# Performance work log

Measured on AMD Instinct MI355X. Metric: run time of the kernel, lower is better.

## Reference

```python
import math
import jax
import jax.numpy as jnp
from jax import lax

D_MODEL = 1024
BATCH = 16
SEQ = 2048
DEPTH = 4

HEAD_DIM = 64
N_GROUPS = 4
MIX_WIDTH = D_MODEL
GROUP_WIDTH = MIX_WIDTH // N_GROUPS
GROUP_HEADS = GROUP_WIDTH // HEAD_DIM
D_FF = 256 * ((8 * D_MODEL // 3 + 255) // 256)
PLE_DIM = 256
ROPE_THETA = 10000.0
EPS = 1e-6
NEG_INF = -1e30

GRID_W = 64
NA_HEADS = GROUP_HEADS
NA_ROWS = 8
NA_COLS = 16
SWA_HEADS = GROUP_HEADS
SWA_KV_HEADS = GROUP_HEADS // 2
SWA_GROUP = SWA_HEADS // SWA_KV_HEADS
SWA_HALF = 128
SWA_BLOCK = 128
DIL_HEADS = GROUP_HEADS
DIL_PATTERNS = ((128, 1), (512, 4), (2048, 16))
DIL_BLOCK = 64
MLA_HEADS = GROUP_HEADS
MLA_Q_LORA = D_MODEL // 4
MLA_KV_LORA = D_MODEL // 8
MLA_NOPE = HEAD_DIM
MLA_ROPE = HEAD_DIM // 2
MLA_V = GROUP_WIDTH // MLA_HEADS
DENSE_BLOCK = 128

NA_IN = 3 * NA_HEADS * HEAD_DIM
SWA_IN = (SWA_HEADS + 2 * SWA_KV_HEADS) * HEAD_DIM
DIL_IN = 3 * DIL_HEADS * HEAD_DIM
MLA_IN = MLA_Q_LORA + MLA_KV_LORA + MLA_ROPE
IN_COLS = NA_IN + SWA_IN + DIL_IN + MLA_IN
IN_SPLITS = (NA_IN, NA_IN + SWA_IN, NA_IN + SWA_IN + DIL_IN)


def rms_norm(x, g):
    xf = x.astype(jnp.float32)
    y = xf * lax.rsqrt(jnp.mean(xf * xf, axis=-1, keepdims=True) + EPS)
    return (y * g.astype(jnp.float32)).astype(x.dtype)


def rope(x, pos):
    half = x.shape[-1] // 2
    inv_freq = ROPE_THETA ** (-jnp.arange(half, dtype=jnp.float32) / half)
    ang = pos.astype(jnp.float32)[:, None] * inv_freq[None, :]
    cos, sin = jnp.cos(ang), jnp.sin(ang)
    xf = x.astype(jnp.float32)
    x1, x2 = xf[..., :half], xf[..., half:]
    return jnp.concatenate([x1 * cos - x2 * sin, x2 * cos + x1 * sin], axis=-1).astype(x.dtype)


def swiglu(u, w_gate, w_up, w_down):
    return (jax.nn.silu(u @ w_gate) * (u @ w_up)) @ w_down


def split_heads(t, n):
    b, s, _ = t.shape
    return t.reshape(b, s, n, -1).transpose(0, 2, 1, 3)


def merge_heads(t):
    b, h, s, d = t.shape
    return t.transpose(0, 2, 1, 3).reshape(b, s, h * d)


def band_attention_stats(q, k, v, half_width, block, scale):
    L = q.shape[-2]
    qb_len = math.gcd(L, block)
    nb = L // qb_len
    kw = qb_len + 2 * half_width
    pad = [(0, 0)] * (k.ndim - 2) + [(half_width, half_width), (0, 0)]
    kp = jnp.pad(k, pad)
    vp = jnp.pad(v, pad)
    starts = jnp.arange(nb) * qb_len
    idx = starts[:, None] + jnp.arange(kw)[None, :]
    kb = jnp.take(kp, idx, axis=-2)
    vb = jnp.take(vp, idx, axis=-2)
    qb = q.reshape(q.shape[:-2] + (nb, qb_len, q.shape[-1]))
    s = jnp.einsum("...gnqd,...nkd->...gnqk", qb, kb).astype(jnp.float32) * scale
    qpos = starts[:, None, None] + jnp.arange(qb_len)[None, :, None]
    kpos = starts[:, None, None] - half_width + jnp.arange(kw)[None, None, :]
    valid = (jnp.abs(kpos - qpos) <= half_width) & (kpos >= 0) & (kpos < L)
    s = jnp.where(valid, s, NEG_INF)
    m = jnp.max(s, axis=-1)
    p = jnp.exp(s - m[..., None])
    l = jnp.sum(p, axis=-1)
    o = jnp.einsum("...gnqk,...nkd->...gnqd", p, vb)
    lead = q.shape[:-2]
    return (m.reshape(lead + (L,)), l.reshape(lead + (L,)), o.reshape(lead + (L, o.shape[-1])))


def neighbourhood_attention(q, k, v, bias_table):
    b, h, t, dh = q.shape
    rows = t // GRID_W
    kr = min(NA_ROWS, rows)
    n_cb = GRID_W // NA_COLS
    kc = 2 * NA_COLS
    r = jnp.arange(rows)
    key_row = jnp.clip(r - kr // 2, 0, rows - kr)[:, None] + jnp.arange(kr)[None, :]
    c0 = jnp.arange(n_cb) * NA_COLS
    key_col = jnp.clip(c0 - NA_COLS // 2, 0, GRID_W - kc)[:, None] + jnp.arange(kc)[None, :]
    key_idx = (key_row[:, None, :, None] * GRID_W + key_col[None, :, None, :]).reshape(rows, n_cb, kr * kc)
    kb = jnp.take(k, key_idx, axis=2)
    vb = jnp.take(v, key_idx, axis=2)
    qb = q.reshape(b, h, rows, n_cb, NA_COLS, dh)
    s = jnp.einsum("bhrcqd,bhrckd->bhrcqk", qb, kb).astype(jnp.float32) * dh ** -0.5
    q_col = c0[:, None] + jnp.arange(NA_COLS)[None, :]
    win_start = jnp.clip(q_col - NA_COLS // 2, 0, GRID_W - NA_COLS)
    kcol = key_col[:, None, None, :]
    ws = win_start[:, :, None, None]
    valid = (kcol >= ws) & (kcol < ws + NA_COLS)
    valid = jnp.broadcast_to(valid, (n_cb, NA_COLS, kr, kc)).reshape(n_cb, NA_COLS, kr * kc)
    d_row = (key_row - r[:, None] + NA_ROWS - 1)[:, None, None, :, None]
    d_col = (jnp.clip(kcol - q_col[:, :, None, None], 1 - NA_COLS, NA_COLS - 1) + NA_COLS - 1)[None]
    bias = bias_table[:, d_row, d_col].reshape(h, rows, n_cb, NA_COLS, kr * kc)
    s = jnp.where(valid, s + bias.astype(jnp.float32), NEG_INF)
    p = jax.nn.softmax(s, axis=-1)
    o = jnp.einsum("bhrcqk,bhrckd->bhrcqd", p.astype(v.dtype), vb)
    return o.reshape(b, h, t, dh)


def na_mixer(z, bias_table):
    q, k, v = jnp.split(z, 3, axis=-1)
    o = neighbourhood_attention(split_heads(q, NA_HEADS), split_heads(k, NA_HEADS),
                                split_heads(v, NA_HEADS), bias_table)
    return merge_heads(o)


def swa_mixer(z, sink, pos):
    b, t, _ = z.shape
    q, k, v = jnp.split(z, [SWA_HEADS * HEAD_DIM, (SWA_HEADS + SWA_KV_HEADS) * HEAD_DIM], axis=-1)
    q = rope(split_heads(q, SWA_HEADS), pos).reshape(b, SWA_KV_HEADS, SWA_GROUP, t, HEAD_DIM)
    k = rope(split_heads(k, SWA_KV_HEADS), pos)
    v = split_heads(v, SWA_KV_HEADS)
    m, l, o = band_attention_stats(q, k, v, SWA_HALF, SWA_BLOCK, HEAD_DIM ** -0.5)
    sk = sink.reshape(SWA_KV_HEADS, SWA_GROUP)[:, :, None].astype(jnp.float32)
    m2 = jnp.maximum(m, sk)
    a = jnp.exp(m - m2)
    o = o * (a / (l * a + jnp.exp(sk - m2)))[..., None]
    return merge_heads(o.reshape(b, SWA_HEADS, t, HEAD_DIM).astype(z.dtype))


def to_residue(x, dil):
    t, d = x.shape[-2], x.shape[-1]
    return jnp.swapaxes(x.reshape(x.shape[:-2] + (t // dil, dil, d)), -3, -2)


def from_residue(x):
    y = jnp.swapaxes(x, -3, -2)
    return y.reshape(y.shape[:-3] + (y.shape[-3] * y.shape[-2], y.shape[-1]))


def dil_mixer(z, pos):
    b, t, _ = z.shape
    q, k, v = jnp.split(z, 3, axis=-1)
    q = rope(split_heads(q, DIL_HEADS), pos)
    k = rope(split_heads(k, DIL_HEADS), pos)
    v = split_heads(v, DIL_HEADS)
    ms, ls, os_ = [], [], []
    for window, dil in DIL_PATTERNS:
        steps = window // 2 // dil
        m, l, o = band_attention_stats(to_residue(q, dil)[..., None, :, :], to_residue(k, dil),
                                       to_residue(v, dil), steps, DIL_BLOCK, HEAD_DIM ** -0.5)
        ms.append(from_residue(m[..., 0, :, None])[..., 0])
        ls.append(from_residue(l[..., 0, :, None])[..., 0])
        os_.append(from_residue(o[..., 0, :, :]))
    m_all = jnp.stack(ms)
    w = jnp.exp(m_all - jnp.max(m_all, axis=0))
    den = jnp.sum(jnp.stack(ls) * w, axis=0)
    num = jnp.sum(jnp.stack(os_) * w[..., None], axis=0)
    return merge_heads((num / den[..., None]).astype(z.dtype))


def dense_block_attention(q, k, v, scale):
    b, h, t, dk = q.shape
    qb_len = math.gcd(t, DENSE_BLOCK)
    qb = q.reshape(b, h, t // qb_len, qb_len, dk).transpose(2, 0, 1, 3, 4)

    def one_block(q_blk):
        s = jnp.einsum("bhqd,bhkd->bhqk", q_blk, k).astype(jnp.float32) * scale
        p = jax.nn.softmax(s, axis=-1)
        return jnp.einsum("bhqk,bhkd->bhqd", p.astype(v.dtype), v)

    o = lax.map(one_block, qb)
    return o.transpose(1, 2, 0, 3, 4).reshape(b, h, t, v.shape[-1])


def mla_mixer(z, q_norm, w_uq, kv_norm, w_ukv, pos):
    b, t, _ = z.shape
    cq, ckv, kpe = jnp.split(z, [MLA_Q_LORA, MLA_Q_LORA + MLA_KV_LORA], axis=-1)
    qf = (rms_norm(cq, q_norm) @ w_uq).reshape(b, t, MLA_HEADS, MLA_NOPE + MLA_ROPE).transpose(0, 2, 1, 3)
    q = jnp.concatenate([qf[..., :MLA_NOPE], rope(qf[..., MLA_NOPE:], pos)], axis=-1)
    kv = (rms_norm(ckv, kv_norm) @ w_ukv).reshape(b, t, MLA_HEADS, MLA_NOPE + MLA_V).transpose(0, 2, 1, 3)
    k_pe = rope(kpe, pos)[:, None]
    k = jnp.concatenate([kv[..., :MLA_NOPE], jnp.broadcast_to(k_pe, (b, MLA_HEADS, t, MLA_ROPE))], axis=-1)
    v = kv[..., MLA_NOPE:]
    o = dense_block_attention(q, k, v, (MLA_NOPE + MLA_ROPE) ** -0.5)
    return merge_heads(o)


def setup_inputs(seed: int = 0) -> dict:
    key = jax.random.key(seed)
    ks = jax.random.split(key, 26)
    f32 = jnp.float32

    def w(k, shape, fan_in):
        return jax.random.normal(k, shape, f32) * (fan_in ** -0.5)

    def g(k, shape):
        return 1.0 + 0.02 * jax.random.normal(k, shape, f32)

    L = DEPTH
    return {
        "x": jax.random.normal(ks[0], (BATCH, SEQ, D_MODEL), f32),
        "p": jax.random.normal(ks[1], (DEPTH, BATCH, SEQ, PLE_DIM), f32),
        "ffn1_norm": g(ks[2], (L, D_MODEL)),
        "ffn1_w_gate": w(ks[3], (L, D_MODEL, D_FF), D_MODEL),
        "ffn1_w_up": w(ks[4], (L, D_MODEL, D_FF), D_MODEL),
        "ffn1_w_down": w(ks[5], (L, D_FF, D_MODEL), D_FF),
        "mix_norm": g(ks[6], (L, D_MODEL)),
        "w_in": w(ks[7], (L, D_MODEL, IN_COLS), D_MODEL),
        "na_bias": 0.1 * jax.random.normal(ks[8], (L, NA_HEADS, 2 * NA_ROWS - 1, 2 * NA_COLS - 1), f32),
        "swa_sink": 0.5 * jax.random.normal(ks[9], (L, SWA_HEADS), f32),
        "mla_q_norm": g(ks[10], (L, MLA_Q_LORA)),
        "mla_w_uq": w(ks[11], (L, MLA_Q_LORA, MLA_HEADS * (MLA_NOPE + MLA_ROPE)), MLA_Q_LORA),
        "mla_kv_norm": g(ks[12], (L, MLA_KV_LORA)),
        "mla_w_ukv": w(ks[13], (L, MLA_KV_LORA, MLA_HEADS * (MLA_NOPE + MLA_V)), MLA_KV_LORA),
        "group_norm": g(ks[14], (L, N_GROUPS, GROUP_WIDTH)),
        "w_out": w(ks[15], (L, MIX_WIDTH, D_MODEL), MIX_WIDTH),
        "ffn2_norm": g(ks[16], (L, D_MODEL)),
        "ffn2_w_gate": w(ks[17], (L, D_MODEL, D_FF), D_MODEL),
        "ffn2_w_up": w(ks[18], (L, D_MODEL, D_FF), D_MODEL),
        "ffn2_w_down": w(ks[19], (L, D_FF, D_MODEL), D_FF),
        "ple_norm": g(ks[20], (L, D_MODEL)),
        "ple_w_gate": w(ks[21], (L, D_MODEL, D_MODEL), D_MODEL),
        "ple_w_proj": w(ks[22], (L, PLE_DIM, D_MODEL), PLE_DIM),
        "final_norm": g(ks[23], (D_MODEL,)),
    }


def reference(x, p, ffn1_norm, ffn1_w_gate, ffn1_w_up, ffn1_w_down, mix_norm, w_in, na_bias,
              swa_sink, mla_q_norm, mla_w_uq, mla_kv_norm, mla_w_ukv, group_norm, w_out,
              ffn2_norm, ffn2_w_gate, ffn2_w_up, ffn2_w_down, ple_norm, ple_w_gate, ple_w_proj,
              final_norm):
    t = x.shape[1]
    pos = jnp.arange(t, dtype=jnp.int32)
# ... rest of the reference not shown
```

## Files before the change

kernel.hip:

```cpp
#include <hip/hip_runtime.h>
#include <hip/hip_cooperative_groups.h>
#include <cstdio>
#include <cstdint>
namespace cg = cooperative_groups;

#ifndef MULTI_LAUNCH
#define MULTI_LAUNCH 0
#endif

#ifndef DUPM
#define DUPM 0
#endif
#ifndef PRO_PARTS
#define PRO_PARTS 7
#endif
#ifndef PHM
#define PHM 0xffff
#endif
#define PH_ON(b) (((PHM) >> (b)) & 1)
#define LAS __attribute__((address_space(3)))
typedef unsigned short bf16_t;
typedef short bf16x8 __attribute__((ext_vector_type(8)));
typedef float f32x4 __attribute__((ext_vector_type(4)));
typedef float f32x16 __attribute__((ext_vector_type(16)));
// ... 450 lines not shown
        default: { const int h = c >> 7, e = c & 127; return e < 64 ? 64 * h + e : 256 + 64 * h + (e - 64); }
    }
}
__device__ __forceinline__ void tr_item(const float* W, int K, int N, const float* gain, bf16_t* dst, int mapid, int item, LAS float* s, int wv) {
    const int tid = ltid(wv);
    const int ncb = (N + 255) >> 8, kb = item / ncb, cb = item % ncb, k0 = kb * 64, c0 = cb * 256;
#pragma unroll
    for (int i = 0; i < 8; ++i) {
        const int kk = i * 8 + (tid >> 6), col = (tid & 63) * 4;
        f32x4 v = (f32x4){0.f, 0.f, 0.f, 0.f};
        if (c0 + col < N) v = *(const f32x4*)(W + (size_t)(k0 + kk) * N + c0 + col);
        if (gain) v *= gain[k0 + kk];
        *(LAS f32x4*)(s + kk * 260 + col) = v;
    }
    __syncthreads();
    const int cc = tid & 255, kh = tid >> 8, c = c0 + cc;
    if (c < N) {
        const int drow = maprow(mapid, c);
        bf16_t* o = dst + (size_t)drow * K + k0 + kh * 32;
#pragma unroll
        for (int q = 0; q < 4; ++q) {
            const LAS float* sp = s + (kh * 32 + q * 8) * 260 + cc;
            u32x4 w; w.x = cvt_pk_bf16(sp[0], sp[260]); w.y = cvt_pk_bf16(sp[2 * 260], sp[3 * 260]); w.z = cvt_pk_bf16(sp[4 * 260], sp[5 * 260]); w.w = cvt_pk_bf16(sp[6 * 260], sp[7 * 260]);
            *(u32x4*)(o + q * 8) = w;
        }
    }
    __syncthreads();
}

struct Args { const float* in[24]; float* out; unsigned char* ws; int ph_lo, ph_hi, coop, pad; };
typedef const __attribute__((address_space(4))) Args* KA;
__device__ __forceinline__ KA kargs() { KA p = (KA)__builtin_amdgcn_kernarg_segment_ptr(); asm volatile("" : "+s"(p)); return p; }

__device__ __forceinline__ void zero_rows(bf16_t* base, int row0, int nrows, int K, int gt, int ngt) {
    const size_t n16 = (size_t)nrows * K / 8; u32x4* p = (u32x4*)(base + (size_t)row0 * K);
    for (size_t i = gt; i < n16; i += ngt) p[i] = (u32x4){0u, 0u, 0u, 0u};
}

__device__ __forceinline__ void prologue(KA a, LAS unsigned char* lds, int wv) {
    LAS float* s = (LAS float*)lds;
    const int G = lgrid(), bid = lbid(), tid = ltid(wv);
    bf16_t* Wbase = (bf16_t*)(a->ws + OFF_W);
#if PRO_PARTS & 1
    constexpr int I_FFN = 16 * 11, I_DN = 44 * 4, I_IN = 16 * 10, I_UQ = 4 * 2, I_UKV = 2 * 2, I_O = 16 * 4, I_PP = 4 * 4;
    constexpr int I_LAYER = 4 * I_FFN + 2 * I_DN + I_IN + I_UQ + I_UKV + 2 * I_O + I_PP;
    for (int it = bid; it < I_LAYER * DEPTH; it += G) {
        const int l = it / I_LAYER; int r = it % I_LAYER;
        int sel = 0;
        if (r >= I_FFN) { r -= I_FFN; sel = 1;
        if (r >= I_FFN) { r -= I_FFN; sel = 2;
        if (r >= I_DN) { r -= I_DN; sel = 3;
        if (r >= I_IN) { r -= I_IN; sel = 4;
        if (r >= I_UQ) { r -= I_UQ; sel = 5;
        if (r >= I_UKV) { r -= I_UKV; sel = 6;
        if (r >= I_O) { r -= I_O; sel = 7;
        if (r >= I_FFN) { r -= I_FFN; sel = 8;
        if (r >= I_FFN) { r -= I_FFN; sel = 9;
        if (r >= I_DN) { r -= I_DN; sel = 10;
        if (r >= I_O) { r -= I_O; sel = 11; } } } } } } } } } } }
        const float* W0; const float* g0 = nullptr; int K, N, mapid; size_t doff;
        switch (sel) {
            case 0: W0 = a->in[3]; g0 = a->in[2]; K = D; N = FF; doff = WL_GU1; mapid = 1; break;
            case 1: W0 = a->in[4]; g0 = a->in[2]; K = D; N = FF; doff = WL_GU1; mapid = 2; break;
            case 2: W0 = a->in[5]; K = FF; N = D; doff = WL_D1; mapid = 0; break;
            case 3: W0 = a->in[7]; g0 = a->in[6]; K = D; N = 2464; doff = WL_IN; mapid = 3; break;
            case 4: W0 = a->in[11]; g0 = a->in[10]; K = 256; N = 384; doff = WL_UQ; mapid = 4; break;
            case 5: W0 = a->in[13]; g0 = a->in[12]; K = 128; N = 512; doff = WL_UKV; mapid = 5; break;
            case 6: W0 = a->in[15]; g0 = a->in[14]; K = D; N = D; doff = WL_O; mapid = 0; break;
            case 7: W0 = a->in[17]; g0 = a->in[16]; K = D; N = FF; doff = WL_GU2; mapid = 1; break;
            case 8: W0 = a->in[18]; g0 = a->in[16]; K = D; N = FF; doff = WL_GU2; mapid = 2; break;
            case 9: W0 = a->in[19]; K = FF; N = D; doff = WL_D2; mapid = 0; break;
            case 10: W0 = a->in[21]; g0 = a->in[20]; K = D; N = D; doff = WL_PG; mapid = 0; break;
            default: W0 = a->in[22]; K = PLE; N = D; doff = WL_PP; mapid = 0; break;
        }
        const float* W = W0 + (size_t)l * K * N;
        const float* gain = g0 ? g0 + (size_t)l * K : nullptr;
        tr_item(W, K, N, gain, Wbase + (size_t)l * WL_SIZE + doff, mapid, r, s, wv);
    }
#endif
    const int gt = bid * 512 + tid, ngt = G * 512;
    for (int l = 0; l < DEPTH; ++l) {
        bf16_t* WL = Wbase + (size_t)l * WL_SIZE;
        zero_rows(WL + WL_IN, 896, 128, D, gt, ngt); zero_rows(WL + WL_IN, 1952, 96, D, gt, ngt); zero_rows(WL + WL_IN, 2048 + 640, 128, D, gt, ngt);
        zero_rows(WL + WL_UQ, 384, 128, 256, gt, ngt);
    }
#if PRO_PARTS & 2
    float* cs64 = (float*)(a->ws + OFF_CS64); float* cs32 = (float*)(a->ws + OFF_CS32);
    for (int i = gt; i < T * 32; i += ngt) {
        const int pos = i >> 5, j = i & 31;
        const float inv = __builtin_amdgcn_exp2f(-(float)j * (13.287712379549449f / 32.0f)); const float ang = (float)pos * inv;
        const float rev = ang * 0.15915494309189535f, fr_ = rev - floorf(rev);
        float* p = cs64 + ((size_t)pos * 8 + (j >> 2)) * 8 + (j & 3);
        p[0] = __builtin_amdgcn_cosf(fr_); p[4] = __builtin_amdgcn_sinf(fr_);
    }
    for (int i = gt; i < T * 16; i += ngt) {
        const int pos = i >> 4, j = i & 15;
        const float inv = __builtin_amdgcn_exp2f(-(float)j * (13.287712379549449f / 16.0f)); const float ang = (float)pos * inv;
        const float rev = ang * 0.15915494309189535f, fr_ = rev - floorf(rev);
        float* p = cs32 + ((size_t)pos * 4 + (j >> 2)) * 8 + (j & 3);
        p[0] = __builtin_amdgcn_cosf(fr_); p[4] = __builtin_amdgcn_sinf(fr_);
    }
#endif
#if PRO_PARTS & 4
    const int lane = tid & 63, gw = bid * 8 + (tid >> 6), ngw = G * 8;
    bf16_t* xb = (bf16_t*)(a->ws + OFF_XBA); float* ss = (float*)(a->ws + OFF_SSA);
    for (int row = gw; row < M; row += ngw) {
        const f32x4* xr = (const f32x4*)(a->in[0] + (size_t)row * D) + lane; f32x4* orow = (f32x4*)(a->out + (size_t)row * D) + lane;
        float sq = 0.f;
#pragma unroll
        for (int j = 0; j < 4; ++j) {
            const f32x4 v = xr[64 * j]; orow[64 * j] = v; sq += dot4(v);
            u32x2 w; w.x = cvt_pk_bf16(v.x, v.y); w.y = cvt_pk_bf16(v.z, v.w);
            *(u32x2*)(xb + (size_t)row * D + 256 * j + lane * 4) = w;
        }
#pragma unroll
        for (int o = 1; o < 64; o <<= 1) sq += __shfl_xor(sq, o);
        if (lane < 16) ss[(size_t)row * 16 + lane] = lane == 0 ? sq : 0.f;
    }
#endif
}

__device__ __forceinline__ void convert_p(KA a, int layer, int wv) {
    const f32x4* src = (const f32x4*)(a->in[1] + (size_t)layer * M * PLE); u32x2* dst = (u32x2*)(a->ws + OFF_VT);
    const size_t n = (size_t)M * PLE / 4;
    const int tid_ = ltid(wv), bid_ = lbid(), G_ = lgrid();
    for (size_t i = (size_t)bid_ * 512 + tid_; i < n; i += (size_t)G_ * 512) {
        const f32x4 v = src[i]; u32x2 w; w.x = cvt_pk_bf16(v.x, v.y); w.y = cvt_pk_bf16(v.z, v.w); dst[i] = w;
    }
}

__device__ __forceinline__ void final_norm(KA a, int wv) {
    const int tid_ = ltid(wv); const int lane = tid_ & 63, gw = lbid() * 8 + (tid_ >> 6), ngw = lgrid() * 8;
    const float* ss = (const float*)(a->ws + OFF_SSA);
    f32x4 g[4];
#pragma unroll
    for (int j = 0; j < 4; ++j) g[j] = ((const f32x4*)a->in[23])[64 * j + lane];
    for (int row = gw; row < M; row += ngw) {
        const float r = rs16(ss, row);
        f32x4* orow = (f32x4*)(a->out + (size_t)row * D) + lane;
#pragma unroll
        for (int j = 0; j < 4; ++j) orow[64 * j] = orow[64 * j] * r * g[j];
    }
}

struct AttnP { const unsigned char* ws; const float* nab; const float* sink; };

template <int MODE>
__device__ __forceinline__ void attn_unit(const AttnP& P0, int unit, LAS float* xch, const LAS float* nabl, int wv) {
    const unsigned char* ws = P0.ws; asm volatile("" : "+s"(ws));
    constexpr int NS = MODE == 0 ? 6 : 4;
    const int lane = vlane(), w = wv, qs = w >> 2, h = w & 3, ql = lane & 31, hh = lane >> 5;
    const int lane16 = lane * 16;
    const int b = unit >> 5, rem = unit & 31;
    int qt, T0 = 0, rr = 0;
    if (MODE == 1) { T0 = 512 * (rem >> 3); rr = 2 * (rem & 7) + qs; qt = T0 + rr + 16 * ql; }
    else qt = 64 * rem + 32 * qs + ql;
    const size_t tokbase = (size_t)b * T;
    const bf16_t* qrow; int khead, group;
    if (MODE == 0) { qrow = (const bf16_t*)(ws + OFF_QM) + (tokbase + qt) * QLD + 96 * h; khead = 18 + h; group = 3; }
    else if (MODE == 1) { qrow = (const bf16_t*)(ws + OFF_ZQ) + (tokbase + qt) * ZQLD + 512 + 64 * h; khead = 6 + h; group = 2; }
    else if (MODE == 2) { qrow = (const bf16_t*)(ws + OFF_ZQ) + (tokbase + qt) * ZQLD + 64 * h; khead = h; group = 0; }
    else { qrow = (const bf16_t*)(ws + OFF_ZQ) + (tokbase + qt) * ZQLD + 256 + 64 * h; khead = 4 + (h >> 1); group = 1; }
    const unsigned char* kfb = ws + OFF_KF + (size_t)b * 64 * 4096 + lane16;
    const unsigned char* vfb = ws + OFF_VT + (size_t)b * 64 * 4096 + lane16;
    const unsigned char* kpe = ws + OFF_KPE + (size_t)b * 64 * 2048 + lane16;
    bf16x8 qf[NS];
#pragma unroll
    for (int s = 0; s < NS; ++s) qf[s] = *(const bf16x8*)(qrow + 16 * s + 8 * hh);
    const float sc = (MODE == 0 ? 0.10206207261596577f : 0.125f) * LOG2E;
    f32x16 o0, o1;
#pragma unroll
    for (int e = 0; e < 16; ++e) { o0[e] = 0.f; o1[e] = 0.f; }
    float mrun = -1e20f, lrun = 0.f;
    if (MODE == 3) { mrun = P0.sink[h] * LOG2E; lrun = hh == 0 ? 1.f : 0.f; }
    const int qrow_g = qt >> 6, qcol = qt & 63;
    const int nseg = MODE == 1 ? 3 : 1;
    for (int seg = 0; seg < nseg; ++seg) {
        int ntile, kb0, kstr, vb0, win, hd = khead;
        if (MODE == 0) { ntile = 64; kb0 = 0; kstr = 1; vb0 = 0; win = 1 << 20; }
        else if (MODE == 2) { ntile = 16; kb0 = 0; kstr = 1; vb0 = 0; win = 0; }
        else if (MODE == 3) { ntile = 9; kb0 = 64 * rem + 32 * qs - 128; kstr = 1; vb0 = kb0; win = 128; }
        else {
            if (seg == 0) { ntile = 20; kb0 = T0 - 64; kstr = 1; vb0 = kb0; win = 64; }
            else if (seg == 1) { ntile = 8; const int us = (T0 >> 2) - 64, r4 = rr & 3; kb0 = 4 * us + r4; kstr = 4; vb0 = r4 * 512 + us; win = 256; hd = khead + 4; }
            else { ntile = 5; const int nst = (T0 >> 4) - 64; kb0 = 16 * nst + rr; kstr = 16; vb0 = rr * 128 + nst; win = 1024; hd = khead + 8; }
        }
        const unsigned char* kfh = kfb + (size_t)hd * HEADB; const unsigned char* vfh = vfb + (size_t)hd * HEADB;
        for (int tau = 0; tau < ntile; ++tau) {
            int kb, vb;
            if (MODE == 2) { const int r0 = min(max(qrow_g - 4, 0), 24); kb = 64 * (r0 + (tau >> 1)) + 32 * (tau & 1); vb = kb; }
            else { kb = kb0 + 32 * kstr * tau; vb = vb0 + 32 * tau; }
            if (MODE == 1 || MODE == 3) { if (kb < 0 || kb >= T) continue; }
            const int ptile = vb >> 5;
            bf16x8 kf[NS];
#pragma unroll
            for (int s = 0; s < NS; ++s) {
                if (MODE == 0 && s >= 4) kf[s] = *(const bf16x8*)(kpe + (size_t)ptile * 2048 + (s - 4) * 1024);
                else kf[s] = *(const bf16x8*)(kfh + (size_t)ptile * 4096 + s * 1024);
            }
            bf16x8 vf[2][2];
#pragma unroll
            for (int db = 0; db < 2; ++db)
#pragma unroll
                for (int t = 0; t < 2; ++t) vf[db][t] = *(const bf16x8*)(vfh + (size_t)ptile * 4096 + (db * 2 + t) * 1024);
            f32x16 sacc;
#pragma unroll
            for (int e = 0; e < 16; ++e) sacc[e] = 0.f;
#pragma unroll
            for (int s = 0; s < NS; ++s) sacc = __builtin_amdgcn_mfma_f32_32x32x16_bf16(kf[s], qf[s], sacc, 0, 0, 0);
            float tmax = -1e30f;
#pragma unroll
            for (int e = 0; e < 16; ++e) {
                const int kt = kb + kstr * (8 * (e >> 2) + 4 * hh + (e & 3));
                float v = sacc[e] * sc;
                if (MODE == 2) {
                    const int kcol = kt & 63, wsx = min(max(qcol - 8, 0), 48);
                    const bool ok = kcol >= wsx && kcol < wsx + 16;
                    const int drow = (kt >> 6) - qrow_g + 7, dcol = min(max(kcol - qcol, -15), 15) + 15;
                    const float bias = nabl[(h * 15 + drow) * 31 + dcol];
                    v = ok ? v + bias : -1e30f;
                } else if (MODE != 0) {
                    const int dlt = kt - qt;
                    const bool ok = (unsigned)kt < (unsigned)T && dlt <= win && dlt >= -win;
                    v = ok ? v : -1e30f;
                }
                sacc[e] = v; tmax = fmaxf(tmax, v);
            }
            tmax = fmaxf(tmax, __shfl_xor(tmax, 32));
            const float mnew = fmaxf(mrun, tmax), alpha = __builtin_amdgcn_exp2f(mrun - mnew);
            mrun = mnew;
            float psum = 0.f;
#pragma unroll
            for (int e = 0; e < 16; ++e) { const float p = __builtin_amdgcn_exp2f(sacc[e] - mnew); sacc[e] = p; psum += p; }
            lrun = lrun * alpha + psum;
#pragma unroll
            for (int e = 0; e < 16; ++e) { o0[e] *= alpha; o1[e] *= alpha; }
            bf16x8 pb[2];
#pragma unroll
            for (int t = 0; t < 2; ++t) {
                u32x4 v; v.x = cvt_pk_bf16(sacc[8 * t + 0], sacc[8 * t + 1]); v.y = cvt_pk_bf16(sacc[8 * t + 2], sacc[8 * t + 3]);
                v.z = cvt_pk_bf16(sacc[8 * t + 4], sacc[8 * t + 5]); v.w = cvt_pk_bf16(sacc[8 * t + 6], sacc[8 * t + 7]);
                pb[t] = __builtin_bit_cast(bf16x8, v);
            }
            o0 = __builtin_amdgcn_mfma_f32_32x32x16_bf16(vf[0][0], pb[0], o0, 0, 0, 0);
            o0 = __builtin_amdgcn_mfma_f32_32x32x16_bf16(vf[0][1], pb[1], o0, 0, 0, 0);
            o1 = __builtin_amdgcn_mfma_f32_32x32x16_bf16(vf[1][0], pb[0], o1, 0, 0, 0);
            o1 = __builtin_amdgcn_mfma_f32_32x32x16_bf16(vf[1][1], pb[1], o1, 0, 0, 0);
        }
    }
    lrun += __shfl_xor(lrun, 32);
    const float inv = 1.0f / lrun;
    float sq = 0.f;
#pragma unroll
    for (int e = 0; e < 16; ++e) { o0[e] *= inv; o1[e] *= inv; sq += o0[e] * o0[e] + o1[e] * o1[e]; }
    sq += __shfl_xor(sq, 32);
    if (hh == 0) xch[w * 32 + ql] = sq;
    __syncthreads();
    const float tot = (xch[(qs * 4 + 0) * 32 + ql] + xch[(qs * 4 + 1) * 32 + ql]) + (xch[(qs * 4 + 2) * 32 + ql] + xch[(qs * 4 + 3) * 32 + ql]);
    const float rg = rsqrtf(tot * (1.0f / 256.0f) + EPS);
    bf16_t* yrow = (bf16_t*)(ws + OFF_XBA) + (tokbase + qt) * D + group * 256 + h * 64 + 4 * hh;
#pragma unroll
    for (int j = 0; j < 4; ++j) {
        u32x2 w0; w0.x = cvt_pk_bf16(o0[4 * j] * rg, o0[4 * j + 1] * rg); w0.y = cvt_pk_bf16(o0[4 * j + 2] * rg, o0[4 * j + 3] * rg);
        u32x2 w1; w1.x = cvt_pk_bf16(o1[4 * j] * rg, o1[4 * j + 1] * rg); w1.y = cvt_pk_bf16(o1[4 * j + 2] * rg, o1[4 * j + 3] * rg);
        *(u32x2*)(yrow + 8 * j) = w0; *(u32x2*)(yrow + 32 + 8 * j) = w1;
    }
}

__device__ __forceinline__ void attn_phase(KA a, int layer, LAS unsigned char* lds, int wv) {
    AttnP P; P.ws = a->ws; P.nab = a->in[8] + (size_t)layer * 4 * 15 * 31; P.sink = a->in[9] + layer * 4;
    LAS float* xch = (LAS float*)lds;
    for (int i = ltid(wv); i < 4 * 15 * 31; i += 512) xch[1024 + i] = P.nab[i] * LOG2E;
    __syncthreads();
    int it = 0;
    const int G_ = lgrid();
    for (int u = lbid(); u < 2048; u += G_, ++it) {
        LAS float* x = xch + (it & 1) * 256;
        const int mode = u >> 9, unit = u & 511;
        if (mode == 0) attn_unit<0>(P, unit, x, xch + 1024, wv);
        else if (mode == 1) attn_unit<1>(P, unit, x, xch + 1024, wv);
        else if (mode == 2) attn_unit<2>(P, unit, x, xch + 1024, wv);
        else attn_unit<3>(P, unit, x, xch + 1024, wv);
    }
    __syncthreads();
}

__device__ __forceinline__ void grid_bar(unsigned* ctr, unsigned target, int wv) {
    asm volatile("s_waitcnt vmcnt(0) lgkmcnt(0)" ::: "memory");
    __builtin_amdgcn_s_barrier();
    if (wv == 0) {
        if (vlane() == 0) {
            __builtin_amdgcn_fence(__ATOMIC_RELEASE, "agent");
            asm volatile("s_waitcnt vmcnt(0)" ::: "memory");
            __hip_atomic_fetch_add(ctr, 1u, __ATOMIC_RELAXED, __HIP_MEMORY_SCOPE_AGENT);
            unsigned spins = 0;
            while (__hip_atomic_load(ctr, __ATOMIC_RELAXED, __HIP_MEMORY_SCOPE_AGENT) < target) { __builtin_amdgcn_s_sleep(2); if (++spins > (1u << 26)) break; }
            __builtin_amdgcn_fence(__ATOMIC_ACQUIRE, "agent");
            asm volatile("s_waitcnt vmcnt(0)" ::: "memory");
        }
    }
    __builtin_amdgcn_s_barrier();
    asm volatile("" ::: "memory");
}

template <int PH>
__device__ __forceinline__ void run_phase(LAS unsigned char* lds, int wv) {
    KA a = kargs();
    unsigned char* ws = a->ws; asm volatile("" : "+s"(ws));
    bf16_t* Wbase = (bf16_t*)(ws + OFF_W);
    bf16_t* xbA = (bf16_t*)(ws + OFF_XBA); bf16_t* xbB = (bf16_t*)(ws + OFF_XBB);
    bf16_t* Hb = (bf16_t*)(ws + OFF_H); bf16_t* zl = (bf16_t*)(ws + OFF_ZL); bf16_t* qm = (bf16_t*)(ws + OFF_QM);
    unsigned char* vf = ws + OFF_VT;
    bf16_t* pb = (bf16_t*)(ws + OFF_VT);
    float* ssA = (float*)(ws + OFF_SSA); float* ssB = (float*)(ws + OFF_SSB); float* mst = (float*)(ws + OFF_MST);
    const float* cs64 = (const float*)(ws + OFF_CS64); const float* cs32 = (const float*)(ws + OFF_CS32);
    if constexpr (PH == 0) { if (PH_ON(0)) prologue(a, lds, wv); }
    else if constexpr (PH == NPH - 1) { if (PH_ON(1)) final_norm(a, wv); }
    else {
        constexpr int l = (PH - 1) / 9, k = (PH - 1) % 9;
        bf16_t* WL = Wbase + (size_t)l * WL_SIZE;
        if constexpr (k == 0) { if (PH_ON(2)) { EpiGU E{ssA, Hb}; run_gemm(wv, lds, xbA, D, M, WL + WL_GU1, D, 5632, D, 0, E); } }
        else if constexpr (k == 1) { if (PH_ON(3)) { EpiRes E{a->out, xbB, ssB, 0.5f}; run_gemm(wv, lds, Hb, FF, M, WL + WL_D1, FF, D, FF, 0, E); } }
        else if constexpr (k == 2) {
            if (PH_ON(4)) { EpiIn E{ssB, ws, mst, cs64, cs32}; run_gemm(wv, lds, xbB, D, M, WL + WL_IN, D, 2048, D, 0, E); }
            if (PH_ON(5)) { EpiVT E{ssB, vf}; run_gemm(wv, lds, WL + WL_IN + (size_t)2048 * D, D, 768, xbB, D, M, D, 0, E); }
        }
        else if constexpr (k == 3) {
            if (PH_ON(6)) { EpiQ E{mst, qm, cs32}; run_gemm(wv, lds, zl, ZLLD, M, WL + WL_UQ, 256, 512, 256, 0, E); }
            if (PH_ON(7)) { EpiK E{mst, ws}; run_gemm(wv, lds, zl + 256, ZLLD, M, WL + WL_UKV, 128, 256, 128, 0, E); }
            if (PH_ON(8)) { EpiVTM E{mst, vf}; run_gemm(wv, lds, WL + WL_UKV + (size_t)256 * 128, 128, 256, zl + 256, ZLLD, M, 128, 128, E); }
        }
        else if constexpr (k == 4) { if (PH_ON(9)) attn_phase(a, l, lds, wv); }
        else if constexpr (k == 5) { if (PH_ON(3)) { EpiRes E{a->out, xbB, ssB, 1.0f}; run_gemm(wv, lds, xbA, D, M, WL + WL_O, D, D, D, 0, E); } }
        else if constexpr (k == 6) { if (PH_ON(2)) { convert_p(a, l, wv); EpiGU E{ssB, Hb}; run_gemm(wv, lds, xbB, D, M, WL + WL_GU2, D, 5632, D, 0, E); } }
        else if constexpr (k == 7) {
            if (PH_ON(3)) { EpiRes E{a->out, xbB, ssB, 0.5f}; run_gemm(wv, lds, Hb, FF, M, WL + WL_D2, FF, D, FF, 0, E); }
            if (PH_ON(10)) { EpiPP E{xbA}; run_gemm(wv, lds, pb, PLE, M, WL + WL_PP, PLE, D, PLE, 0, E); }
        }
        else { if (PH_ON(11)) { EpiGate E{a->out, ssB, xbA, ssA}; run_gemm(wv, lds, xbB, D, M, WL + WL_PG, D, D, D, 0, E); } }
    }
}
template <int PH>
__device__ __forceinline__ void run_from(LAS unsigned char* lds, int ph_lo, int ph_hi, int wv) {
    if constexpr (PH < NPH) {
        if (PH >= ph_lo && PH < ph_hi) {
            run_phase<PH>(lds, wv);
            if constexpr (PH > 0 && PH < NPH - 1) { if constexpr ((DUPM >> ((PH - 1) % 9)) & 1) { __syncthreads(); run_phase<PH>(lds, wv); } }
            if constexpr (PH == 0 && ((DUPM >> 9) & 1)) { __syncthreads(); run_phase<PH>(lds, wv); }
            if (PH + 1 < ph_hi && kargs()->coop) {
                if constexpr (PH == 0) cg::this_grid().sync();
                else grid_bar((unsigned*)(kargs()->ws + OFF_BAR), (unsigned)PH * (unsigned)lgrid(), wv);
            }
        }
        run_from<PH + 1>(lds, ph_lo, ph_hi, wv);
    }
}
__global__ void __launch_bounds__(512, 2) mega(Args a_unused) {
    extern __shared__ __attribute__((aligned(16))) unsigned char lds_raw[];
    LAS unsigned char* lds = (LAS unsigned char*)lds_raw;
    const int ph_lo = kargs()->ph_lo, ph_hi = kargs()->ph_hi;
    const int wv = __builtin_amdgcn_readfirstlane((int)threadIdx.x >> 6);
    run_from<0>(lds, ph_lo, ph_hi, wv);
}

extern "C" void kernel_launch(void* const* d_in, const int* in_sizes, int n_in, void* d_out, int out_size, void* d_ws, size_t ws_size, hipStream_t stream) {
    static int grid = 0;
    if (grid == 0) {
        if (n_in != 24 || ws_size < WS_END) { fprintf(stderr, "kernel_launch: n_in %d ws %zu (need %zu)\n", n_in, ws_size, (size_t)WS_END); grid = -1; return; }
        int dev = 0, cus = 0, per_cu = 0;
        hipGetDevice(&dev); hipDeviceGetAttribute(&cus, hipDeviceAttributeMultiprocessorCount, dev);
        if (hipFuncSetAttribute((const void*)mega, hipFuncAttributeMaxDynamicSharedMemorySize, LDS_BYTES) != hipSuccess) { fprintf(stderr, "hipFuncSetAttribute failed\n"); grid = -1; return; }
        if (hipOccupancyMaxActiveBlocksPerMultiprocessor(&per_cu, (const void*)mega, 512, LDS_BYTES) != hipSuccess || per_cu < 1) per_cu = 1;
        (void)hipGetLastError();
        grid = cus * per_cu;
    }
    if (grid < 0) return;
    (void)hipMemsetAsync((char*)d_ws + OFF_BAR, 0, 256, stream);
    Args a{};
    for (int i = 0; i < 24; ++i) a.in[i] = (const float*)d_in[i];
    a.out = (float*)d_out; a.ws = (unsigned char*)d_ws;
#if MULTI_LAUNCH
    for (int ph = 0; ph < NPH; ++ph) {
        a.ph_lo = ph; a.ph_hi = ph + 1; a.coop = 0;
        hipLaunchKernelGGL(mega, dim3(grid), dim3(512), LDS_BYTES, stream, a);
    }
#else
    a.ph_lo = 0; a.ph_hi = NPH; a.coop = 1;
    void* args[] = {&a};
    hipError_t e = hipLaunchCooperativeKernel((void*)mega, dim3(grid), dim3(512), args, LDS_BYTES, stream);
    if (e != hipSuccess) fprintf(stderr, "cooperative launch failed: %s (grid %d)\n", hipGetErrorString(e), grid);
#endif
}
```

Before: 9.381 ms.

## Restructure attention phase: MLA dual-query tiles, K/V prefetch, cheaper masking

Adds a dedicated MLA attention routine in which each wave processes two 32-query tiles against every shared K/V tile. This halves K/V loads per query and cuts the MLA work units from 512 to 256. The generic attention loop now prefetches the next tile's K/V registers and computes its valid tile range up front instead of skipping tiles inside the loop. It also skips masking on fully-in-window tiles, folds the scale into the exp via fma, and skips output rescaling when no lane's running max changed. Work units are remapped across blocks, presumably to spread them over XCDs. The cost is higher register pressure from the prefetch and dual accumulators, which could reduce occupancy.

```diff
diff --git a/kernel.hip b/kernel.hip
--- a/kernel.hip
+++ b/kernel.hip
@@ -626,9 +626,9 @@
     const int lane = vlane(), w = wv, qs = w >> 2, h = w & 3, ql = lane & 31, hh = lane >> 5;
     const int lane16 = lane * 16;
     const int b = unit >> 5, rem = unit & 31;
-    int qt, T0 = 0, rr = 0;
-    if (MODE == 1) { T0 = 512 * (rem >> 3); rr = 2 * (rem & 7) + qs; qt = T0 + rr + 16 * ql; }
-    else qt = 64 * rem + 32 * qs + ql;
+    int qt, T0 = 0, rr = 0, qmin, qmax;
+    if (MODE == 1) { T0 = 512 * (rem >> 3); rr = 2 * (rem & 7) + qs; qt = T0 + rr + 16 * ql; qmin = T0 + rr; qmax = qmin + 496; }
+    else { qmin = 64 * rem + 32 * qs; qt = qmin + ql; qmax = qmin + 31; }
     const size_t tokbase = (size_t)b * T;
     const bf16_t* qrow; int khead, group;
     if (MODE == 0) { qrow = (const bf16_t*)(ws + OFF_QM) + (tokbase + qt) * QLD + 96 * h; khead = 18 + h; group = 3; }
@@ -647,68 +647,87 @@
     for (int e = 0; e < 16; ++e) { o0[e] = 0.f; o1[e] = 0.f; }
     float mrun = -1e20f, lrun = 0.f;
     if (MODE == 3) { mrun = P0.sink[h] * LOG2E; lrun = hh == 0 ? 1.f : 0.f; }
-    const int qrow_g = qt >> 6, qcol = qt & 63;
+    const int qcol = qt & 63;
     const int nseg = MODE == 1 ? 3 : 1;
     for (int seg = 0; seg < nseg; ++seg) {
         int ntile, kb0, kstr, vb0, win, hd = khead;
         if (MODE == 0) { ntile = 64; kb0 = 0; kstr = 1; vb0 = 0; win = 1 << 20; }
-        else if (MODE == 2) { ntile = 16; kb0 = 0; kstr = 1; vb0 = 0; win = 0; }
-        else if (MODE == 3) { ntile = 9; kb0 = 64 * rem + 32 * qs - 128; kstr = 1; vb0 = kb0; win = 128; }
+        else if (MODE == 2) { ntile = 16; kb0 = 64 * min(max(rem - 4, 0), 24); kstr = 1; vb0 = kb0; win = 0; }
+        else if (MODE == 3) { ntile = 9; kb0 = qmin - 128; kstr = 1; vb0 = kb0; win = 128; }
         else {
             if (seg == 0) { ntile = 20; kb0 = T0 - 64; kstr = 1; vb0 = kb0; win = 64; }
             else if (seg == 1) { ntile = 8; const int us = (T0 >> 2) - 64, r4 = rr & 3; kb0 = 4 * us + r4; kstr = 4; vb0 = r4 * 512 + us; win = 256; hd = khead + 4; }
             else { ntile = 5; const int nst = (T0 >> 4) - 64; kb0 = 16 * nst + rr; kstr = 16; vb0 = rr * 128 + nst; win = 1024; hd = khead + 8; }
         }
+        const int kstep = 32 * kstr;
+        int tlo = 0, thi = ntile;
+        if (MODE == 1 || MODE == 3) { tlo = kb0 < 0 ? (-kb0 + kstep - 1) / kstep : 0; thi = min(ntile, (T - kb0 + kstep - 1) / kstep); }
         const unsigned char* kfh = kfb + (size_t)hd * HEADB; const unsigned char* vfh = vfb + (size_t)hd * HEADB;
-        for (int tau = 0; tau < ntile; ++tau) {
-            int kb, vb;
-            if (MODE == 2) { const int r0 = min(max(qrow_g - 4, 0), 24); kb = 64 * (r0 + (tau >> 1)) + 32 * (tau & 1); vb = kb; }
-            else { kb = kb0 + 32 * kstr * tau; vb = vb0 + 32 * tau; }
-            if (MODE == 1 || MODE == 3) { if (kb < 0 || kb >= T) continue; }
-            const int ptile = vb >> 5;
-            bf16x8 kf[NS];
-#pragma unroll
-            for (int s = 0; s < NS; ++s) {
-                if (MODE == 0 && s >= 4) kf[s] = *(const bf16x8*)(kpe + (size_t)ptile * 2048 + (s - 4) * 1024);
-                else kf[s] = *(const bf16x8*)(kfh + (size_t)ptile * 4096 + s * 1024);
-            }
-            bf16x8 vf[2][2];
-#pragma unroll
-            for (int db = 0; db < 2; ++db)
-#pragma unroll
-                for (int t = 0; t < 2; ++t) vf[db][t] = *(const bf16x8*)(vfh + (size_t)ptile * 4096 + (db * 2 + t) * 1024);
+        bf16x8 kf[NS], vf[4];
+        {
+            const int pt = (vb0 >> 5) + tlo;
+#pragma unroll
+            for (int s = 0; s < NS; ++s) kf[s] = (MODE == 0 && s >= 4) ? *(const bf16x8*)(kpe + (size_t)pt * 2048 + (s - 4) * 1024) : *(const bf16x8*)(kfh + (size_t)pt * 4096 + s * 1024);
+#pragma unroll
+            for (int j = 0; j < 4; ++j) vf[j] = *(const bf16x8*)(vfh + (size_t)pt * 4096 + j * 1024);
+        }
+        for (int tau = tlo; tau < thi; ++tau) {
+            const int kb = kb0 + kstep * tau;
+            bf16x8 kn[NS], vn[4];
+            {
+                const int pt = (vb0 >> 5) + min(tau + 1, thi - 1);
+#pragma unroll
+                for (int s = 0; s < NS; ++s) kn[s] = (MODE == 0 && s >= 4) ? *(const bf16x8*)(kpe + (size_t)pt * 2048 + (s - 4) * 1024) : *(const bf16x8*)(kfh + (size_t)pt * 4096 + s * 1024);
+#pragma unroll
+                for (int j = 0; j < 4; ++j) vn[j] = *(const bf16x8*)(vfh + (size_t)pt * 4096 + j * 1024);
+            }
             f32x16 sacc;
 #pragma unroll
             for (int e = 0; e < 16; ++e) sacc[e] = 0.f;
 #pragma unroll
             for (int s = 0; s < NS; ++s) sacc = __builtin_amdgcn_mfma_f32_32x32x16_bf16(kf[s], qf[s], sacc, 0, 0, 0);
-            float tmax = -1e30f;
-#pragma unroll
-            for (int e = 0; e < 16; ++e) {
-                const int kt = kb + kstr * (8 * (e >> 2) + 4 * hh + (e & 3));
-                float v = sacc[e] * sc;
-                if (MODE == 2) {
-                    const int kcol = kt & 63, wsx = min(max(qcol - 8, 0), 48);
-                    const bool ok = kcol >= wsx && kcol < wsx + 16;
-                    const int drow = (kt >> 6) - qrow_g + 7, dcol = min(max(kcol - qcol, -15), 15) + 15;
-                    const float bias = nabl[(h * 15 + drow) * 31 + dcol];
-                    v = ok ? v + bias : -1e30f;
-                } else if (MODE != 0) {
-                    const int dlt = kt - qt;
-                    const bool ok = (unsigned)kt < (unsigned)T && dlt <= win && dlt >= -win;
-                    v = ok ? v : -1e30f;
-                }
-                sacc[e] = v; tmax = fmaxf(tmax, v);
-            }
+            if (MODE == 2) {
+                const int c0 = 32 * (tau & 1), wsx = min(max(qcol - 8, 0), 48);
+                const int mb = c0 - wsx + 4 * hh;
+                const int drow = (kb >> 6) - rem + 7;
+                const LAS float* bp = nabl + (h * 15 + drow) * 31 + c0 - qcol + 15 + 4 * hh;
+#pragma unroll
+                for (int e = 0; e < 16; ++e) {
+                    const int o = 8 * (e >> 2) + (e & 3);
+                    const float v = sacc[e] * sc + bp[o];
+                    sacc[e] = (unsigned)(mb + o) < 16u ? v : -1e30f;
+                }
+            } else if (MODE != 0) {
+                const bool full = (kb + 31 * kstr - qmin <= win) && (qmax - kb <= win);
+                if (!full) {
+                    const int mb = kb - qt + win + 4 * hh * kstr;
+#pragma unroll
+                    for (int e = 0; e < 16; ++e) {
+                        const int o = (8 * (e >> 2) + (e & 3)) * kstr;
+                        sacc[e] = (unsigned)(mb + o) <= (unsigned)(2 * win) ? sacc[e] : -1e30f;
+                    }
+                }
+            }
+            float tmax = fmaxf(fmaxf(sacc[0], sacc[1]), fmaxf(sacc[2], sacc[3]));
+#pragma unroll
+            for (int e = 4; e < 16; e += 4) tmax = fmaxf(tmax, fmaxf(fmaxf(sacc[e], sacc[e + 1]), fmaxf(sacc[e + 2], sacc[e + 3])));
             tmax = fmaxf(tmax, __shfl_xor(tmax, 32));
-            const float mnew = fmaxf(mrun, tmax), alpha = __builtin_amdgcn_exp2f(mrun - mnew);
+            if (MODE != 2) tmax *= sc;
+            const float mnew = fmaxf(mrun, tmax);
+            const bool grow = mnew > mrun;
+            const float alpha = __builtin_amdgcn_exp2f(mrun - mnew);
             mrun = mnew;
             float psum = 0.f;
 #pragma unroll
-            for (int e = 0; e < 16; ++e) { const float p = __builtin_amdgcn_exp2f(sacc[e] - mnew); sacc[e] = p; psum += p; }
+            for (int e = 0; e < 16; ++e) {
+                const float p = MODE == 2 ? __builtin_amdgcn_exp2f(sacc[e] - mnew) : __builtin_amdgcn_exp2f(__builtin_fmaf(sacc[e], sc, -mnew));
+                sacc[e] = p; psum += p;
+            }
             lrun = lrun * alpha + psum;
-#pragma unroll
-            for (int e = 0; e < 16; ++e) { o0[e] *= alpha; o1[e] *= alpha; }
+            if (__builtin_amdgcn_ballot_w64(grow) != 0ull) {
+#pragma unroll
+                for (int e = 0; e < 16; ++e) { o0[e] *= alpha; o1[e] *= alpha; }
+            }
             bf16x8 pb[2];
 #pragma unroll
             for (int t = 0; t < 2; ++t) {
@@ -716,10 +735,14 @@
                 v.z = cvt_pk_bf16(sacc[8 * t + 4], sacc[8 * t + 5]); v.w = cvt_pk_bf16(sacc[8 * t + 6], sacc[8 * t + 7]);
                 pb[t] = __builtin_bit_cast(bf16x8, v);
             }
-            o0 = __builtin_amdgcn_mfma_f32_32x32x16_bf16(vf[0][0], pb[0], o0, 0, 0, 0);
-            o0 = __builtin_amdgcn_mfma_f32_32x32x16_bf16(vf[0][1], pb[1], o0, 0, 0, 0);
-            o1 = __builtin_amdgcn_mfma_f32_32x32x16_bf16(vf[1][0], pb[0], o1, 0, 0, 0);
-            o1 = __builtin_amdgcn_mfma_f32_32x32x16_bf16(vf[1][1], pb[1], o1, 0, 0, 0);
+            o0 = __builtin_amdgcn_mfma_f32_32x32x16_bf16(vf[0], pb[0], o0, 0, 0, 0);
+            o0 = __builtin_amdgcn_mfma_f32_32x32x16_bf16(vf[1], pb[1], o0, 0, 0, 0);
+            o1 = __builtin_amdgcn_mfma_f32_32x32x16_bf16(vf[2], pb[0], o1, 0, 0, 0);
+            o1 = __builtin_amdgcn_mfma_f32_32x32x16_bf16(vf[3], pb[1], o1, 0, 0, 0);
+#pragma unroll
+            for (int s = 0; s < NS; ++s) kf[s] = kn[s];
+#pragma unroll
+            for (int j = 0; j < 4; ++j) vf[j] = vn[j];
         }
     }
     lrun += __shfl_xor(lrun, 32);
@@ -741,20 +764,119 @@
     }
 }
 
+__device__ __forceinline__ void sm_pv(f32x16& sacc, f32x16& o0, f32x16& o1, float& mrun, float& lrun, const bf16x8 (&vf)[4], float sc) {
+    float tmax = fmaxf(fmaxf(sacc[0], sacc[1]), fmaxf(sacc[2], sacc[3]));
+#pragma unroll
+    for (int e = 4; e < 16; e += 4) tmax = fmaxf(tmax, fmaxf(fmaxf(sacc[e], sacc[e + 1]), fmaxf(sacc[e + 2], sacc[e + 3])));
+    tmax = fmaxf(tmax, __shfl_xor(tmax, 32)) * sc;
+    const float mnew = fmaxf(mrun, tmax);
+    const bool grow = mnew > mrun;
+    const float alpha = __builtin_amdgcn_exp2f(mrun - mnew);
+    mrun = mnew;
+    float psum = 0.f;
+#pragma unroll
+    for (int e = 0; e < 16; ++e) { const float p = __builtin_amdgcn_exp2f(__builtin_fmaf(sacc[e], sc, -mnew)); sacc[e] = p; psum += p; }
+    lrun = lrun * alpha + psum;
+    if (__builtin_amdgcn_ballot_w64(grow) != 0ull) {
+#pragma unroll
+        for (int e = 0; e < 16; ++e) { o0[e] *= alpha; o1[e] *= alpha; }
+    }
+    bf16x8 pb[2];
+#pragma unroll
+    for (int t = 0; t < 2; ++t) {
+        u32x4 v; v.x = cvt_pk_bf16(sacc[8 * t + 0], sacc[8 * t + 1]); v.y = cvt_pk_bf16(sacc[8 * t + 2], sacc[8 * t + 3]);
+        v.z = cvt_pk_bf16(sacc[8 * t + 4], sacc[8 * t + 5]); v.w = cvt_pk_bf16(sacc[8 * t + 6], sacc[8 * t + 7]);
+        pb[t] = __builtin_bit_cast(bf16x8, v);
+    }
+    o0 = __builtin_amdgcn_mfma_f32_32x32x16_bf16(vf[0], pb[0], o0, 0, 0, 0);
+    o0 = __builtin_amdgcn_mfma_f32_32x32x16_bf16(vf[1], pb[1], o0, 0, 0, 0);
+    o1 = __builtin_amdgcn_mfma_f32_32x32x16_bf16(vf[2], pb[0], o1, 0, 0, 0);
+    o1 = __builtin_amdgcn_mfma_f32_32x32x16_bf16(vf[3], pb[1], o1, 0, 0, 0);
+}
+__device__ __forceinline__ void attn_mla(const AttnP& P0, int unit, LAS float* xch, int wv) {
+    const unsigned char* ws = P0.ws; asm volatile("" : "+s"(ws));
+    const int lane = vlane(), w = wv, qs = w >> 2, h = w & 3, ql = lane & 31, hh = lane >> 5;
+    const int lane16 = lane * 16;
+    const int b = unit >> 4, q0 = 128 * (unit & 15) + 64 * qs;
+    const size_t tokbase = (size_t)b * T;
+    const bf16_t* qrA = (const bf16_t*)(ws + OFF_QM) + (tokbase + q0 + ql) * QLD + 96 * h;
+    const bf16_t* qrB = qrA + 32 * QLD;
+    const unsigned char* kfh = ws + OFF_KF + (size_t)(18 + h) * HEADB + (size_t)b * 64 * 4096 + lane16;
+    const unsigned char* vfh = ws + OFF_VT + (size_t)(18 + h) * HEADB + (size_t)b * 64 * 4096 + lane16;
+    const unsigned char* kpe = ws + OFF_KPE + (size_t)b * 64 * 2048 + lane16;
+    bf16x8 qA[6], qB[6];
+#pragma unroll
+    for (int s = 0; s < 6; ++s) { qA[s] = *(const bf16x8*)(qrA + 16 * s + 8 * hh); qB[s] = *(const bf16x8*)(qrB + 16 * s + 8 * hh); }
+    const float sc = 0.10206207261596577f * LOG2E;
+    f32x16 oA0, oA1, oB0, oB1;
+#pragma unroll
+    for (int e = 0; e < 16; ++e) { oA0[e] = 0.f; oA1[e] = 0.f; oB0[e] = 0.f; oB1[e] = 0.f; }
+    float mA = -1e20f, lA = 0.f, mB = -1e20f, lB = 0.f;
+    bf16x8 kf[6], vf[4];
+#pragma unroll
+    for (int s = 0; s < 6; ++s) kf[s] = s >= 4 ? *(const bf16x8*)(kpe + (s - 4) * 1024) : *(const bf16x8*)(kfh + s * 1024);
+#pragma unroll
+    for (int j = 0; j < 4; ++j) vf[j] = *(const bf16x8*)(vfh + j * 1024);
+    for (int tau = 0; tau < 64; ++tau) {
+        bf16x8 kn[6], vn[4];
+        const int pt = min(tau + 1, 63);
+#pragma unroll
+        for (int s = 0; s < 6; ++s) kn[s] = s >= 4 ? *(const bf16x8*)(kpe + (size_t)pt * 2048 + (s - 4) * 1024) : *(const bf16x8*)(kfh + (size_t)pt * 4096 + s * 1024);
+#pragma unroll
+        for (int j = 0; j < 4; ++j) vn[j] = *(const bf16x8*)(vfh + (size_t)pt * 4096 + j * 1024);
+        f32x16 sa, sb;
+#pragma unroll
+        for (int e = 0; e < 16; ++e) { sa[e] = 0.f; sb[e] = 0.f; }
+#pragma unroll
+        for (int s = 0; s < 6; ++s) { sa = __builtin_amdgcn_mfma_f32_32x32x16_bf16(kf[s], qA[s], sa, 0, 0, 0); sb = __builtin_amdgcn_mfma_f32_32x32x16_bf16(kf[s], qB[s], sb, 0, 0, 0); }
+        sm_pv(sa, oA0, oA1, mA, lA, vf, sc);
+        sm_pv(sb, oB0, oB1, mB, lB, vf, sc);
+#pragma unroll
+        for (int s = 0; s < 6; ++s) kf[s] = kn[s];
+#pragma unroll
+        for (int j = 0; j < 4; ++j) vf[j] = vn[j];
+    }
+    lA += __shfl_xor(lA, 32); lB += __shfl_xor(lB, 32);
+    const float iA = 1.0f / lA, iB = 1.0f / lB;
+    float sqA = 0.f, sqB = 0.f;
+#pragma unroll
+    for (int e = 0; e < 16; ++e) { oA0[e] *= iA; oA1[e] *= iA; oB0[e] *= iB; oB1[e] *= iB; sqA += oA0[e] * oA0[e] + oA1[e] * oA1[e]; sqB += oB0[e] * oB0[e] + oB1[e] * oB1[e]; }
+    sqA += __shfl_xor(sqA, 32); sqB += __shfl_xor(sqB, 32);
+    if (hh == 0) { xch[w * 64 + ql] = sqA; xch[w * 64 + 32 + ql] = sqB; }
+    __syncthreads();
+    const LAS float* xq = xch + qs * 256 + ql;
+    const float rA = rsqrtf(((xq[0] + xq[64]) + (xq[128] + xq[192])) * (1.0f / 256.0f) + EPS);
+    const float rB = rsqrtf(((xq[32] + xq[96]) + (xq[160] + xq[224])) * (1.0f / 256.0f) + EPS);
+    bf16_t* yA = (bf16_t*)(ws + OFF_XBA) + (tokbase + q0 + ql) * D + 3 * 256 + h * 64 + 4 * hh;
+    bf16_t* yB = yA + 32 * D;
+#pragma unroll
+    for (int j = 0; j < 4; ++j) {
+        u32x2 w0; w0.x = cvt_pk_bf16(oA0[4 * j] * rA, oA0[4 * j + 1] * rA); w0.y = cvt_pk_bf16(oA0[4 * j + 2] * rA, oA0[4 * j + 3] * rA);
+        u32x2 w1; w1.x = cvt_pk_bf16(oA1[4 * j] * rA, oA1[4 * j + 1] * rA); w1.y = cvt_pk_bf16(oA1[4 * j + 2] * rA, oA1[4 * j + 3] * rA);
+        *(u32x2*)(yA + 8 * j) = w0; *(u32x2*)(yA + 32 + 8 * j) = w1;
+        u32x2 w2; w2.x = cvt_pk_bf16(oB0[4 * j] * rB, oB0[4 * j + 1] * rB); w2.y = cvt_pk_bf16(oB0[4 * j + 2] * rB, oB0[4 * j + 3] * rB);
+        u32x2 w3; w3.x = cvt_pk_bf16(oB1[4 * j] * rB, oB1[4 * j + 1] * rB); w3.y = cvt_pk_bf16(oB1[4 * j + 2] * rB, oB1[4 * j + 3] * rB);
+        *(u32x2*)(yB + 8 * j) = w2; *(u32x2*)(yB + 32 + 8 * j) = w3;
+    }
+}
+
 __device__ __forceinline__ void attn_phase(KA a, int layer, LAS unsigned char* lds, int wv) {
     AttnP P; P.ws = a->ws; P.nab = a->in[8] + (size_t)layer * 4 * 15 * 31; P.sink = a->in[9] + layer * 4;
     LAS float* xch = (LAS float*)lds;
     for (int i = ltid(wv); i < 4 * 15 * 31; i += 512) xch[1024 + i] = P.nab[i] * LOG2E;
     __syncthreads();
     int it = 0;
-    const int G_ = lgrid();
-    for (int u = lbid(); u < 2048; u += G_, ++it) {
-        LAS float* x = xch + (it & 1) * 256;
-        const int mode = u >> 9, unit = u & 511;
-        if (mode == 0) attn_unit<0>(P, unit, x, xch + 1024, wv);
-        else if (mode == 1) attn_unit<1>(P, unit, x, xch + 1024, wv);
-        else if (mode == 2) attn_unit<2>(P, unit, x, xch + 1024, wv);
-        else attn_unit<3>(P, unit, x, xch + 1024, wv);
+    const int G_ = lgrid(), bid_ = lbid();
+    const int vcu = (G_ & 7) == 0 ? (bid_ & 7) * (G_ >> 3) + (bid_ >> 3) : bid_;
+    for (int u = vcu; u < 256 + 3 * 512; u += G_, ++it) {
+        LAS float* x = xch + (it & 1) * 512;
+        if (u < 256) attn_mla(P, u, x, wv);
+        else {
+            const int mode = 1 + ((u - 256) >> 9), unit = (u - 256) & 511;
+            if (mode == 1) attn_unit<1>(P, unit, x, xch + 1024, wv);
+            else if (mode == 2) attn_unit<2>(P, unit, x, xch + 1024, wv);
+            else attn_unit<3>(P, unit, x, xch + 1024, wv);
+        }
     }
     __syncthreads();
 }
```

New measurement: 8.867 ms. 5.5% less time.
